# Kernel optimization log

Measured on AMD Instinct MI355X. Metric: run time of the kernel, lower is better.

## Reference

```python
import jax, jax.numpy as jnp
from jax import lax
import numpy as np

D_MODEL = 1024
BATCH = 8
SEQ = 2048
DEPTH = 2
DEC_BATCH = 128
DEC_SEQ = 1
PAST_LEN = 8192

D_POOL = D_MODEL // 4
POOL_WINDOWS = (2, 4, 8, 16)
N_POOL_GROUPS = 4
POOL_GC = D_POOL // N_POOL_GROUPS
POOL_BUF = 15
D_SGU = D_MODEL // 4
CHUNK = 128
N_SGU_GROUPS = 4
SGU_GC = D_SGU // N_SGU_GROUPS
HEAD_DIM = 64
N_HEADS = (D_MODEL // 2) // HEAD_DIM
N_KV_HEADS = 2
Q_PER_KV = N_HEADS // N_KV_HEADS
D_ATTN = N_HEADS * HEAD_DIM
D_KV = N_KV_HEADS * HEAD_DIM
WINDOW = 128
BLOCK = 128
ROPE_THETA = 10000.0
N_BRANCHES = 3
SPLIT_SIZES = (D_POOL, D_POOL, D_SGU, D_SGU, D_SGU, D_ATTN, D_KV, D_KV, D_ATTN, N_BRANCHES * D_MODEL)
D_IN = 2 * D_POOL + 3 * D_SGU + 2 * D_ATTN + 2 * D_KV + N_BRANCHES * D_MODEL
V_OFF = 2 * D_POOL + 3 * D_SGU + D_ATTN + D_KV
ALPHA = (2.0 * DEPTH) ** 0.25
BETA = (8.0 * DEPTH) ** -0.25
LN_EPS = 1e-5
NEG_INF = -1e30


def layer_norm(x, g, b):
    xf = x.astype(jnp.float32)
    mu = xf.mean(-1, keepdims=True)
    var = jnp.square(xf - mu).mean(-1, keepdims=True)
    y = (xf - mu) * lax.rsqrt(var + LN_EPS)
    return (y * g.astype(jnp.float32) + b.astype(jnp.float32)).astype(x.dtype)


def split_in(h):
    offs = np.cumsum(SPLIT_SIZES)[:-1].tolist()
    return jnp.split(h, offs, axis=-1)


def rope(x, pos):
    half = HEAD_DIM // 2
    inv = ROPE_THETA ** (-jnp.arange(half, dtype=jnp.float32) / half)
    ang = pos.astype(jnp.float32)[:, None] * inv[None, :]
    cos = jnp.cos(ang)[None, :, None, :]
    sin = jnp.sin(ang)[None, :, None, :]
    xf = x.astype(jnp.float32)
    x1, x2 = xf[..., :half], xf[..., half:]
    return jnp.concatenate([x1 * cos - x2 * sin, x2 * cos + x1 * sin], axis=-1).astype(x.dtype)


def pool_mix(xa_ext, n_hist, pos, pool_w, pool_scale):
    B, L, _ = xa_ext.shape
    T = L - n_hist
    xg = xa_ext.astype(jnp.float32).reshape(B, L, N_POOL_GROUPS, POOL_GC)
    cs = jnp.cumsum(xg, axis=1)
    outs = []
    for g, w in enumerate(POOL_WINDOWS):
        csg = cs[:, :, g]
        shifted = jnp.pad(csg, ((0, 0), (w, 0), (0, 0)))[:, :L]
        win_sum = (csg - shifted)[:, n_hist:]
        cnt = jnp.minimum(pos + 1, w).astype(jnp.float32)
        outs.append(win_sum / cnt[None, :, None] - xg[:, n_hist:, g])
    pooled = jnp.stack(outs, axis=2)
    mixed = jnp.einsum('btgc,gcd->btgd', pooled, pool_w.astype(jnp.float32)).reshape(B, T, D_POOL)
    return (mixed * pool_scale.astype(jnp.float32)).astype(xa_ext.dtype)


def sgu_spatial(v_chunks, sgu_w, sgu_b):
    tc = v_chunks.shape[2]
    mask = jnp.tril(jnp.ones((tc, tc), dtype=bool))
    w = jnp.where(mask[None], sgu_w[:, :tc, :tc], 0.0).astype(v_chunks.dtype)
    s = jnp.einsum('gts,bnsgc->bntgc', w, v_chunks)
    return s + jnp.transpose(sgu_b[:, :tc])[None, None, :, :, None].astype(v_chunks.dtype)


def sink_softmax(scores, allowed, sinks):
    scores = jnp.where(allowed, scores, NEG_INF)
    sink = sinks.astype(jnp.float32).reshape(N_KV_HEADS, Q_PER_KV, 1, 1)
    m = jnp.maximum(scores.max(-1, keepdims=True), sink)
    p = jnp.exp(scores - m)
    return p / (p.sum(-1, keepdims=True) + jnp.exp(sink - m))


def banded_window_attention(q, k, v, sinks):
    B, L = q.shape[:2]
    NB = L // BLOCK
    qb = q.reshape(B, NB, BLOCK, N_KV_HEADS, Q_PER_KV, HEAD_DIM)
    kb = k.reshape(B, NB, BLOCK, N_KV_HEADS, HEAD_DIM)
    vb = v.reshape(B, NB, BLOCK, N_KV_HEADS, HEAD_DIM)
    pad = ((0, 0), (1, 0), (0, 0), (0, 0), (0, 0))
    keys = jnp.concatenate([jnp.pad(kb, pad)[:, :NB], kb], axis=2)
    vals = jnp.concatenate([jnp.pad(vb, pad)[:, :NB], vb], axis=2)
    scores = jnp.einsum('bnqkgd,bnskd->bnkgqs', qb, keys).astype(jnp.float32) * (HEAD_DIM ** -0.5)
    blk = jnp.arange(NB, dtype=jnp.int32)[:, None] * BLOCK
    q_pos = blk + jnp.arange(BLOCK, dtype=jnp.int32)[None, :]
    k_pos = blk - BLOCK + jnp.arange(2 * BLOCK, dtype=jnp.int32)[None, :]
    diff = q_pos[:, :, None] - k_pos[:, None, :]
    allowed = (diff >= 0) & (diff <= WINDOW) & (k_pos[:, None, :] >= 0)
    probs = sink_softmax(scores, allowed[None, :, None, None], sinks)
    out = jnp.einsum('bnkgqs,bnskd->bnqkgd', probs.astype(vals.dtype), vals)
    return out.reshape(B, L, D_ATTN)


def window_decode_attention(q, keys, vals, pos, sinks):
    Bd, T = q.shape[:2]
    qg = q.reshape(Bd, T, N_KV_HEADS, Q_PER_KV, HEAD_DIM)
    scores = jnp.einsum('btkgd,bskd->bkgts', qg, keys).astype(jnp.float32) * (HEAD_DIM ** -0.5)
    k_pos = jnp.concatenate([PAST_LEN - WINDOW + jnp.arange(WINDOW, dtype=jnp.int32), pos])
    diff = pos[:, None] - k_pos[None, :]
    allowed = (diff >= 0) & (diff <= WINDOW)
    probs = sink_softmax(scores, allowed, sinks)
    out = jnp.einsum('bkgts,bskd->btkgd', probs.astype(vals.dtype), vals)
    return out.reshape(Bd, T, D_ATTN)


def merge_and_norm(x, ya, za, yb, zb, yc, zc, gates, b_gate, w_pa, w_pb, w_pc, w_out, ln_g, ln_b):
    lead = gates.shape[:-1]
    g = jax.nn.sigmoid((gates.reshape(lead + (N_BRANCHES, D_MODEL)) + b_gate).astype(jnp.float32)).astype(x.dtype)
    oa = jnp.einsum('blc,cd->bld', ya * jax.nn.silu(za), w_pa)
    ob = jnp.einsum('blc,cd->bld', yb * jax.nn.silu(zb), w_pb)
    oc = jnp.einsum('blc,cd->bld', yc * jax.nn.silu(zc), w_pc)
    merged = g[..., 0, :] * oa + g[..., 1, :] * ob + g[..., 2, :] * oc
    out = jnp.einsum('bld,de->ble', merged, w_out)
    return layer_norm(ALPHA * x + out, ln_g, ln_b)


def layer_prompt(x, w_in, b_gate, pool_w, pool_scale, sgu_ln_g, sgu_ln_b, sgu_w, sgu_b, attn_sinks,
                 w_pa, w_pb, w_pc, w_out, ln_g, ln_b):
    B, L, _ = x.shape
    pos = jnp.arange(L, dtype=jnp.int32)
    xa, za, u, v, zb, q, k, vv, zc, gates = split_in(jnp.einsum('bld,de->ble', x, w_in))
    ya = pool_mix(xa, 0, pos, pool_w, pool_scale)
    vn = layer_norm(v, sgu_ln_g, sgu_ln_b)
    yb = u * sgu_spatial(vn.reshape(B, L // CHUNK, CHUNK, N_SGU_GROUPS, SGU_GC), sgu_w, sgu_b).reshape(B, L, D_SGU)
    qr = rope(q.reshape(B, L, N_HEADS, HEAD_DIM), pos)
    kr = rope(k.reshape(B, L, N_KV_HEADS, HEAD_DIM), pos)
    vr = vv.reshape(B, L, N_KV_HEADS, HEAD_DIM)
    yc = banded_window_attention(qr, kr, vr, attn_sinks)
    y = merge_and_norm(x, ya, za, yb, zb, yc, zc, gates, b_gate, w_pa, w_pb, w_pc, w_out, ln_g, ln_b)
    return y, xa[:, L - POOL_BUF:], kr[:, L - WINDOW:], vr[:, L - WINDOW:]


def layer_sample(x, pool_buf, k_buf, v_buf, w_in, b_gate, pool_w, pool_scale, sgu_ln_g, sgu_ln_b, sgu_w, sgu_b,
                 attn_sinks, w_pa, w_pb, w_pc, w_out, ln_g, ln_b):
    Bd, T, _ = x.shape
    pos = PAST_LEN + jnp.arange(T, dtype=jnp.int32)
    xa, za, u, v, zb, q, k, vv, zc, gates = split_in(jnp.einsum('bld,de->ble', x, w_in))
    xa_ext = jnp.concatenate([pool_buf.astype(xa.dtype), xa], axis=1)
    ya = pool_mix(xa_ext, POOL_BUF, pos, pool_w, pool_scale)
    vn = layer_norm(v, sgu_ln_g, sgu_ln_b)
    yb = u * sgu_spatial(vn.reshape(Bd, 1, T, N_SGU_GROUPS, SGU_GC), sgu_w, sgu_b).reshape(Bd, T, D_SGU)
    qr = rope(q.reshape(Bd, T, N_HEADS, HEAD_DIM), pos)
    kr = rope(k.reshape(Bd, T, N_KV_HEADS, HEAD_DIM), pos)
    vr = vv.reshape(Bd, T, N_KV_HEADS, HEAD_DIM)
    keys = jnp.concatenate([k_buf.astype(kr.dtype), kr], axis=1)
    vals = jnp.concatenate([v_buf.astype(vr.dtype), vr], axis=1)
    yc = window_decode_attention(qr, keys, vals, pos, attn_sinks)
    y = merge_and_norm(x, ya, za, yb, zb, yc, zc, gates, b_gate, w_pa, w_pb, w_pc, w_out, ln_g, ln_b)
    return y, xa_ext[:, T:], keys[:, T:], vals[:, T:], vn


def setup_inputs(seed: int = 0) -> dict:
    key = jax.random.key(seed)
    ks = jax.random.split(key, 20)
    f32 = jnp.float32
    nrm = lambda k, s: jax.random.normal(k, s, dtype=f32)
    w_in = nrm(ks[5], (DEPTH, D_MODEL, D_IN)) * D_MODEL ** -0.5
    w_in = w_in.at[:, :, V_OFF:V_OFF + D_KV].multiply(BETA)
    return {
        "x_prompt": nrm(ks[0], (BATCH, SEQ, D_MODEL)),
        "x_sample": nrm(ks[1], (DEC_BATCH, DEC_SEQ, D_MODEL)),
        "state_pool": nrm(ks[2], (DEPTH, DEC_BATCH, POOL_BUF, D_POOL)),
        "cache_k_win": nrm(ks[3], (DEPTH, DEC_BATCH, WINDOW, N_KV_HEADS, HEAD_DIM)),
        "cache_v_win": nrm(ks[4], (DEPTH, DEC_BATCH, WINDOW, N_KV_HEADS, HEAD_DIM)),
        "w_in": w_in,
        "b_gate": 0.02 * nrm(ks[6], (DEPTH, N_BRANCHES, D_MODEL)),
        "pool_w": nrm(ks[7], (DEPTH, N_POOL_GROUPS, POOL_GC, POOL_GC)) * POOL_GC ** -0.5,
        "pool_scale": 1.0 + 0.1 * nrm(ks[8], (DEPTH, D_POOL)),
        "sgu_ln_g": 1.0 + 0.1 * nrm(ks[9], (DEPTH, D_SGU)),
        "sgu_ln_b": 0.02 * nrm(ks[10], (DEPTH, D_SGU)),
        "sgu_w": nrm(ks[11], (DEPTH, N_SGU_GROUPS, CHUNK, CHUNK)) * CHUNK ** -0.5,
        "sgu_b": 1.0 + 0.1 * nrm(ks[12], (DEPTH, N_SGU_GROUPS, CHUNK)),
        "attn_sinks": 0.5 * nrm(ks[13], (DEPTH, N_HEADS)),
        "w_proj_a": nrm(ks[14], (DEPTH, D_POOL, D_MODEL)) * D_POOL ** -0.5 * BETA,
        "w_proj_b": nrm(ks[15], (DEPTH, D_SGU, D_MODEL)) * D_SGU ** -0.5 * BETA,
        "w_proj_c": nrm(ks[16], (DEPTH, D_ATTN, D_MODEL)) * D_ATTN ** -0.5 * BETA,
        "w_out": nrm(ks[17], (DEPTH, D_MODEL, D_MODEL)) * D_MODEL ** -0.5 * BETA,
        "ln_g": 1.0 + 0.1 * nrm(ks[18], (DEPTH, D_MODEL)),
        "ln_b": 0.02 * nrm(ks[19], (DEPTH, D_MODEL)),
    }


def reference(x_prompt, x_sample, state_pool, cache_k_win, cache_v_win, w_in, b_gate, pool_w, pool_scale,
              sgu_ln_g, sgu_ln_b, sgu_w, sgu_b, attn_sinks, w_proj_a, w_proj_b, w_proj_c, w_out, ln_g, ln_b):
    y_p, y_s = x_prompt, x_sample
    pool_p, kp, vp, pool_s, ksm, vsm, chunk_v = [], [], [], [], [], [], []
    for l in range(DEPTH):
        lw = (w_in[l], b_gate[l], pool_w[l], pool_scale[l], sgu_ln_g[l], sgu_ln_b[l], sgu_w[l], sgu_b[l],
              attn_sinks[l], w_proj_a[l], w_proj_b[l], w_proj_c[l], w_out[l], ln_g[l], ln_b[l])
        y_p, sp, kpl, vpl = layer_prompt(y_p, *lw)
        y_s, ss, ksl, vsl, cvl = layer_sample(y_s, state_pool[l], cache_k_win[l], cache_v_win[l], *lw)
        pool_p.append(sp); kp.append(kpl); vp.append(vpl)
        pool_s.append(ss); ksm.append(ksl); vsm.append(vsl); chunk_v.append(cvl)
    new_state_pool_prompt = jnp.stack(pool_p)
    new_cache_k_win_prompt = jnp.stack(kp)
    new_cache_v_win_prompt = jnp.stack(vp)
# ... rest of the reference not shown
```

## Files before the change

kernel.hip:

```cpp
#include <hip/hip_runtime.h>
#include <hip/hip_cooperative_groups.h>
#include <cstdio>
#include <cstdint>
namespace cg = cooperative_groups;

#define LAS __attribute__((address_space(3)))
#define GAS __attribute__((address_space(1)))
typedef unsigned short bf16_t;
typedef short bf16x8 __attribute__((ext_vector_type(8)));
typedef float f32x4 __attribute__((ext_vector_type(4)));
typedef float f32x2 __attribute__((ext_vector_type(2)));
typedef float f32x16 __attribute__((ext_vector_type(16)));
typedef unsigned u32x4 __attribute__((ext_vector_type(4)));
typedef unsigned u32x2 __attribute__((ext_vector_type(2)));

constexpr int DM = 1024, NB = 8, SEQ = 2048, DEPTH = 2, DB = 128;
constexpr int MP = NB * SEQ;
constexpr int MS = DB;
constexpr int MREAL = MP + MS;
constexpr int MPAD = 16640;
constexpr int DIN = 5632, H1W = 2560, GW = 3072;
constexpr int C_XA = 0, C_ZA = 256, C_U = 512, C_V = 768, C_ZB = 1024, C_Q = 1280, C_K = 1792, C_VV = 1920, C_ZC = 2048;
constexpr float ALPHA = 1.4142135623730951f;
constexpr float LN_EPS = 1e-5f;
constexpr float LOG2E = 1.4426950408889634f;
constexpr size_t O_YP = 0, O_YS = 16777216, O_POOLP = 16908288, O_KP = 16969728, O_VP = 17231872, O_POOLS = 17494016,
                 O_KS = 18477056, O_VS = 22671360, O_CVS = 26865664;
constexpr size_t MiB = 1u << 20;
constexpr size_t WS_CTL = 0, CTL_ZERO_BYTES = 65536;
constexpr size_t WS_ROPE = 1 * MiB;
constexpr size_t WS_PWT = 2 * MiB;
constexpr size_t WS_WIN = 4 * MiB;
constexpr size_t WS_WP = 26 * MiB;
constexpr size_t WS_WOUT = 30 * MiB;
constexpr size_t WS_X1 = 34 * MiB;
constexpr size_t WS_H1 = 67 * MiB;
constexpr size_t WS_GT = 149 * MiB;
constexpr size_t WS_END = 247 * MiB;
constexpr int ROPE_N = 2049 * 32;

typedef __bf16 bf16x2_t __attribute__((ext_vector_type(2)));
__device__ __forceinline__ unsigned cvt_pk_bf16(float lo, float hi) { f32x2 v = {lo, hi}; bf16x2_t b = __builtin_convertvector(v, bf16x2_t); return __builtin_bit_cast(unsigned, b); }
__device__ __forceinline__ float bf_lo(unsigned w) { return __uint_as_float(w << 16); }
__device__ __forceinline__ float bf_hi(unsigned w) { return __uint_as_float(w & 0xffff0000u); }
__device__ __forceinline__ float bf2f(bf16_t b) { return __uint_as_float((unsigned)b << 16); }
__device__ __forceinline__ float sigmoidf_(float v) { return __builtin_amdgcn_rcpf(1.0f + __builtin_amdgcn_exp2f(-v * LOG2E)); }
__device__ __forceinline__ float siluf_(float v) { return v * sigmoidf_(v); }
__device__ __forceinline__ int opaque_tid() { int t = threadIdx.x; asm volatile("" : "+v"(t)); return t; }
__device__ __forceinline__ float wave_sum(float v) {
#pragma unroll
    for (int o = 1; o < 64; o <<= 1) v += __shfl_xor(v, o);
    return v;
}
__device__ __forceinline__ float wave_max(float v) {
#pragma unroll
    for (int o = 1; o < 64; o <<= 1) v = fmaxf(v, __shfl_xor(v, o));
    return v;
}

namespace pg8 {
#define PG8_LAS __attribute__((address_space(3)))
constexpr int BM = 256, BK = 64, HALF = 128, HTB = HALF * BK * 2, STAGE_BYTES = 8 * HTB, NXCD = 8, WGM = 8;
__host__ __device__ __forceinline__ int lds_byte(int r, int c) { const int st = (r >> 4) * 2 + (c >> 5), rr = r & 15, cc = c & 31, ob = rr * 64 + cc * 2; return st * 1024 + (ob ^ (((ob >> 9) & 1) << 5)); }
__host__ __device__ __forceinline__ void stage_rc(int b, int& R, int& C) { const int st = b / 1024, sb = b % 1024, swz = sb ^ (((sb >> 9) & 1) << 5); R = (st >> 1) * 16 + swz / 64; C = (st & 1) * 32 + (swz % 64) / 2; }
__host__ __device__ __forceinline__ int perm32(int rho) { const int n = rho >> 4, i = rho & 15; return 8 * (i >> 2) + 4 * n + (i & 3); }

struct Unit { int pm, pn; };
struct Gemm { const bf16_t* A; const bf16_t* Bt; int M, N, K; };

struct StaticOrder {
    int nM, nN, nwg, G, c;
    __host__ __device__ void init(int M, int N, int G_, int c_) { nM = M / BM; nN = N / BM; nwg = nM * nN; G = G_; c = c_; }
    __host__ __device__ bool next(int i, Unit& u) const {
        const long L = (long)i * G + c; if (L >= nwg) return false;
        int wgid = (int)L; { const int q = nwg / NXCD, r = nwg % NXCD, xcd = wgid % NXCD, off = wgid / NXCD; wgid = (xcd < r ? xcd * (q + 1) : r * (q + 1) + (xcd - r) * q) + off; }
        const int nig = WGM * nN, gid = wgid / nig, fm = gid * WGM, gsz = (nM - fm) < WGM ? (nM - fm) : WGM;
        u.pm = fm + ((wgid % nig) % gsz); u.pn = (wgid % nig) / gsz; return true;
    }
    __device__ __forceinline__ void a_ready(const Unit&) const {}
    __device__ __forceinline__ void done(const Unit&) const {}
};


struct EpiInProj {
    static constexpr bool PERM = true, AFTER_DRAIN = false, HAS_MID = false;
    bf16_t* H1; bf16_t* GT; const float* bgate; const float* ropec; const float* ropes;
    __device__ __forceinline__ void mid(f32x4 (&)[2][2][4][2], const Unit&, int, int, int, int, int) const {}
    __device__ __forceinline__ void operator()(const f32x4 (&acc)[2][2][4][2], const Unit& u, int wr, int wc, int fr, int fq) const {
        int row0 = u.pm * BM + wr * 64 + fr;
        asm volatile("" : "+v"(row0));
        if (u.pn >= 10) {
            const int colg = (u.pn - 10) * BM + wc * 32 + 8 * fq;
            f32x4 bv[2][2];
#pragma unroll
            for (int bj = 0; bj < 2; ++bj)
#pragma unroll
                for (int n = 0; n < 2; ++n) bv[bj][n] = *(const f32x4*)(bgate + colg + bj * HALF + 4 * n);
#pragma unroll
            for (int ai = 0; ai < 2; ++ai)
#pragma unroll
                for (int m = 0; m < 4; ++m) { bf16_t* rowp = GT + (size_t)(row0 + ai * HALF + m * 16) * GW + colg;
#pragma unroll
                    for (int bj = 0; bj < 2; ++bj) { const f32x4 v0 = acc[ai][bj][m][0] + bv[bj][0], v1 = acc[ai][bj][m][1] + bv[bj][1];
                        u32x4 w; w.x = cvt_pk_bf16(sigmoidf_(v0[0]), sigmoidf_(v0[1])); w.y = cvt_pk_bf16(sigmoidf_(v0[2]), sigmoidf_(v0[3]));
                        w.z = cvt_pk_bf16(sigmoidf_(v1[0]), sigmoidf_(v1[1])); w.w = cvt_pk_bf16(sigmoidf_(v1[2]), sigmoidf_(v1[3]));
                        *(u32x4*)(rowp + bj * HALF) = w; } }
        } else {
            const int colt = u.pn * BM;
            const bool anyrope = (u.pn >= 5 && u.pn <= 7);
            const int d0 = 16 * (wc & 1) + 4 * fq;
#pragma unroll
            for (int ai = 0; ai < 2; ++ai)
#pragma unroll
                for (int m = 0; m < 4; ++m) { const int row = row0 + ai * HALF + m * 16; bf16_t* rowp = H1 + (size_t)row * H1W + colt;
                    f32x4 c4 = (f32x4){1.f, 1.f, 1.f, 1.f}, s4 = (f32x4){0.f, 0.f, 0.f, 0.f};
                    if (anyrope) { const int pidx = row < MP ? (row & (SEQ - 1)) : 2048; c4 = *(const f32x4*)(ropec + pidx * 32 + d0); s4 = *(const f32x4*)(ropes + pidx * 32 + d0); }
#pragma unroll
                    for (int bj = 0; bj < 2; ++bj) {
                        const bool rp = (u.pn == 5 || u.pn == 6 || (u.pn == 7 && bj == 0));
                        const f32x4 x1 = acc[ai][bj][m][0], x2 = acc[ai][bj][m][1];
                        if (rp) {
                            const f32x4 y1 = x1 * c4 - x2 * s4, y2 = x2 * c4 + x1 * s4;
                            bf16_t* hp = rowp + bj * HALF + 64 * (wc >> 1) + d0;
                            u32x2 a; a.x = cvt_pk_bf16(y1[0], y1[1]); a.y = cvt_pk_bf16(y1[2], y1[3]);
                            u32x2 b; b.x = cvt_pk_bf16(y2[0], y2[1]); b.y = cvt_pk_bf16(y2[2], y2[3]);
                            *(u32x2*)hp = a; *(u32x2*)(hp + 32) = b;
                        } else {
                            u32x4 w; w.x = cvt_pk_bf16(x1[0], x1[1]); w.y = cvt_pk_bf16(x1[2], x1[3]); w.z = cvt_pk_bf16(x2[0], x2[1]); w.w = cvt_pk_bf16(x2[2], x2[3]);
                            *(u32x4*)(rowp + bj * HALF + wc * 32 + 8 * fq) = w;
                        }
                    }
                    asm volatile("" ::: "memory"); }
        }
    }
};

struct EpiMerge {
    static constexpr bool PERM = true, AFTER_DRAIN = false, HAS_MID = true;
    bf16_t* O; const bf16_t* GT;
    __device__ __forceinline__ void mid(f32x4 (&acc)[2][2][4][2], const Unit& u, int wr, int wc, int fr, int fq, int which) const {
        int row0 = u.pm * BM + wr * 64 + fr, col0 = u.pn * BM + wc * 32 + 8 * fq;
        asm volatile("" : "+v"(row0), "+v"(col0));
#pragma unroll
        for (int ai = 0; ai < 2; ++ai)
#pragma unroll
            for (int m = 0; m < 4; ++m) { const bf16_t* gp = GT + (size_t)(row0 + ai * HALF + m * 16) * GW + which * DM + col0;
#pragma unroll
                for (int bj = 0; bj < 2; ++bj) { const u32x4 ga = *(const u32x4*)(gp + bj * HALF), gb = *(const u32x4*)(gp + DM + bj * HALF);
                    f32x4 r0, r1;
                    r0[0] = bf_lo(ga.x) * __builtin_amdgcn_rcpf(fmaxf(bf_lo(gb.x), 1e-30f)); r0[1] = bf_hi(ga.x) * __builtin_amdgcn_rcpf(fmaxf(bf_hi(gb.x), 1e-30f));
                    r0[2] = bf_lo(ga.y) * __builtin_amdgcn_rcpf(fmaxf(bf_lo(gb.y), 1e-30f)); r0[3] = bf_hi(ga.y) * __builtin_amdgcn_rcpf(fmaxf(bf_hi(gb.y), 1e-30f));
                    r1[0] = bf_lo(ga.z) * __builtin_amdgcn_rcpf(fmaxf(bf_lo(gb.z), 1e-30f)); r1[1] = bf_hi(ga.z) * __builtin_amdgcn_rcpf(fmaxf(bf_hi(gb.z), 1e-30f));
// ... 432 lines not shown
#pragma unroll
            for (int g4 = 0; g4 < 4; ++g4) {
                const int c0 = 32 * ct + 8 * g4 + 4 * hi;
                const u32x2 uu = *(const u32x2*)(hrow + C_U + g * 64 + c0), zz = *(const u32x2*)(hrow + C_ZB + g * 64 + c0);
                const float y0 = bf_lo(uu.x) * (acc[ct][4 * g4 + 0] + sb) * siluf_(bf_lo(zz.x)), y1 = bf_hi(uu.x) * (acc[ct][4 * g4 + 1] + sb) * siluf_(bf_hi(zz.x));
                const float y2 = bf_lo(uu.y) * (acc[ct][4 * g4 + 2] + sb) * siluf_(bf_lo(zz.y)), y3 = bf_hi(uu.y) * (acc[ct][4 * g4 + 3] + sb) * siluf_(bf_hi(zz.y));
                u32x2 w; w.x = cvt_pk_bf16(y0, y1); w.y = cvt_pk_bf16(y2, y3);
                *(u32x2*)(grow + c0) = w;
            }
    }
    __syncthreads();
}

constexpr int XA_STRIDE = 528;
__device__ __forceinline__ void pool_unit(LAS unsigned char* sm, int b, int n, const bf16_t* H1, bf16_t* G, const LayerW& L, float* outP) {
    const int tid = opaque_tid(), lane = tid & 63, wave = __builtin_amdgcn_readfirstlane(tid >> 6), r32 = lane & 31, hi = lane >> 5;
    const int m0 = b * SEQ + n * 128;
    for (int c = tid; c < 143 * 32; c += NTHR) {
        const int i = c >> 5, ch = c & 31;
        u32x4 v = (u32x4){0u, 0u, 0u, 0u};
        if (!(n == 0 && i < 15)) v = *(const u32x4*)(H1 + (size_t)(m0 - 15 + i) * H1W + C_XA + ch * 8);
        *(LAS u32x4*)(sm + i * XA_STRIDE + ch * 16) = v;
        if (outP != nullptr && n == 15 && i >= 128) {
            const size_t o = ((size_t)b * 15 + (i - 128)) * 256 + ch * 8;
            *(f32x4*)(outP + o) = (f32x4){bf_lo(v.x), bf_hi(v.x), bf_lo(v.y), bf_hi(v.y)}; *(f32x4*)(outP + o + 4) = (f32x4){bf_lo(v.z), bf_hi(v.z), bf_lo(v.w), bf_hi(v.w)};
        }
    }
    __syncthreads();
    const int g = wave >> 1, th = wave & 1, wg = 2 << g;
#pragma unroll 1
    for (int ti = 0; ti < 2; ++ti) {
        const int tt = 2 * th + ti, t = 32 * tt + r32, pos = 128 * n + t;
        const float invc = 1.0f / (float)((pos + 1 < wg) ? (pos + 1) : wg);
        f32x16 acc[2]; acc[0] = f32x16{}; acc[1] = f32x16{};
#pragma unroll 1
        for (int ks = 0; ks < 4; ++ks) {
            const int c0 = g * 64 + 16 * ks + 8 * hi;
            const LAS unsigned char* xp = sm + (t + 15) * XA_STRIDE + c0 * 2;
            const u32x4 self = *(const LAS u32x4*)xp;
            float sum[8];
            sum[0] = bf_lo(self.x); sum[1] = bf_hi(self.x); sum[2] = bf_lo(self.y); sum[3] = bf_hi(self.y); sum[4] = bf_lo(self.z); sum[5] = bf_hi(self.z); sum[6] = bf_lo(self.w); sum[7] = bf_hi(self.w);
#pragma unroll 1
            for (int jj = 1; jj < wg; ++jj) {
                const u32x4 v = *(const LAS u32x4*)(xp - jj * XA_STRIDE);
                sum[0] += bf_lo(v.x); sum[1] += bf_hi(v.x); sum[2] += bf_lo(v.y); sum[3] += bf_hi(v.y); sum[4] += bf_lo(v.z); sum[5] += bf_hi(v.z); sum[6] += bf_lo(v.w); sum[7] += bf_hi(v.w);
            }
            u32x4 pw;
            pw.x = cvt_pk_bf16(sum[0] * invc - bf_lo(self.x), sum[1] * invc - bf_hi(self.x)); pw.y = cvt_pk_bf16(sum[2] * invc - bf_lo(self.y), sum[3] * invc - bf_hi(self.y));
            pw.z = cvt_pk_bf16(sum[4] * invc - bf_lo(self.z), sum[5] * invc - bf_hi(self.z)); pw.w = cvt_pk_bf16(sum[6] * invc - bf_lo(self.w), sum[7] * invc - bf_hi(self.w));
            const bf16x8 pf = __builtin_bit_cast(bf16x8, pw);
#pragma unroll
            for (int dt = 0; dt < 2; ++dt) {
                const bf16x8 af = *(const bf16x8*)(L.PWT + ((size_t)(g * 64 + 32 * dt + r32)) * 64 + 16 * ks + 8 * hi);
                acc[dt] = __builtin_amdgcn_mfma_f32_32x32x16_bf16(af, pf, acc[dt], 0, 0, 0);
            }
        }
        const bf16_t* hrow = H1 + (size_t)(m0 + t) * H1W;
        bf16_t* grow = G + (size_t)(m0 + t) * DM + g * 64;
#pragma unroll
        for (int dt = 0; dt < 2; ++dt)
#pragma unroll
            for (int g4 = 0; g4 < 4; ++g4) {
                const int d0 = 32 * dt + 8 * g4 + 4 * hi;
                const f32x4 ps = *(const f32x4*)(L.pool_scale + g * 64 + d0);
                const u32x2 zz = *(const u32x2*)(hrow + C_ZA + g * 64 + d0);
                const float y0 = acc[dt][4 * g4 + 0] * ps[0] * siluf_(bf_lo(zz.x)), y1 = acc[dt][4 * g4 + 1] * ps[1] * siluf_(bf_hi(zz.x));
                const float y2 = acc[dt][4 * g4 + 2] * ps[2] * siluf_(bf_lo(zz.y)), y3 = acc[dt][4 * g4 + 3] * ps[3] * siluf_(bf_hi(zz.y));
                u32x2 w; w.x = cvt_pk_bf16(y0, y1); w.y = cvt_pk_bf16(y2, y3);
                *(u32x2*)(grow + d0) = w;
            }
    }
    __syncthreads();
}

__device__ __forceinline__ void sample_unit(LAS unsigned char* sm, int bs, const bf16_t* H1, bf16_t* G, const LayerW& L, float* outPoolS, float* outKS, float* outVS, float* outCV) {
    const int tid = opaque_tid(), lane = tid & 63, wave = __builtin_amdgcn_readfirstlane(tid >> 6);
    const int m = MP + bs;
    LAS float* hrow = (LAS float*)sm;
    LAS float* pl = hrow + 2560;
    LAS float* sc = pl + 256;
    for (int c = tid; c < H1W; c += NTHR) hrow[c] = bf2f(H1[(size_t)m * H1W + c]);
    __syncthreads();
    bf16_t* grow = G + (size_t)m * DM;
    if (tid < 256) {
        const int g = tid >> 6, wg = 2 << g;
        const float xa = hrow[C_XA + tid];
        float s = xa;
        const float* pb = L.state_pool + (size_t)bs * 15 * 256 + tid;
        for (int j = 0; j < wg - 1; ++j) s += pb[(size_t)(14 - j) * 256];
        pl[tid] = s / (float)wg - xa;
        outPoolS[((size_t)bs * 15 + 14) * 256 + tid] = xa;
    } else {
        const int ch = tid - 256, g = ch >> 6;
        const f32x4 xv = *(const LAS f32x4*)(hrow + C_V + 4 * lane);
        const float mean = wave_sum((xv[0] + xv[1]) + (xv[2] + xv[3])) * (1.f / 256.f);
        const f32x4 dv = xv - mean;
        const float var = wave_sum((dv[0] * dv[0] + dv[1] * dv[1]) + (dv[2] * dv[2] + dv[3] * dv[3])) * (1.f / 256.f);
        const float rstd = 1.0f / sqrtf(var + LN_EPS);
        const float vn = (hrow[C_V + ch] - mean) * rstd * L.sgu_g[ch] + L.sgu_b_ln[ch];
        outCV[(size_t)bs * 256 + ch] = vn;
        const float sv = L.sgu_w[(size_t)g * 128 * 128] * vn + L.sgu_b[g * 128];
        const float yb = hrow[C_U + ch] * sv * siluf_(hrow[C_ZB + ch]);
        grow[256 + ch] = (bf16_t)(cvt_pk_bf16(yb, 0.f) & 0xffffu);
    }
    {
        const int key = tid & 127, hq = tid >> 7, kvh = hq >> 1;
        const float* kp = L.cache_k + (((size_t)bs * 128 + key) * 2 + kvh) * 64;
        const LAS float* q0 = hrow + C_Q + (2 * hq) * 64; const LAS float* q1 = q0 + 64;
        float s0 = 0.f, s1 = 0.f;
#pragma unroll 4
        for (int d = 0; d < 64; d += 4) { const f32x4 kv = *(const f32x4*)(kp + d);
            s0 += kv[0] * q0[d] + kv[1] * q0[d + 1] + kv[2] * q0[d + 2] + kv[3] * q0[d + 3];
            s1 += kv[0] * q1[d] + kv[1] * q1[d + 1] + kv[2] * q1[d + 2] + kv[3] * q1[d + 3]; }
        sc[(2 * hq) * 132 + key] = s0 * 0.125f; sc[(2 * hq + 1) * 132 + key] = s1 * 0.125f;
        if (tid < 8) { const LAS float* q = hrow + C_Q + tid * 64; const LAS float* kn = hrow + C_K + (tid >> 2) * 64; float s = 0.f;
            for (int d = 0; d < 64; ++d) s += q[d] * kn[d];
            sc[tid * 132 + 128] = s * 0.125f; }
        if (tid < 128) { outKS[((size_t)bs * 128 + 127) * 128 + tid] = hrow[C_K + tid]; outVS[((size_t)bs * 128 + 127) * 128 + tid] = hrow[C_VV + tid]; }
    }
    __syncthreads();
    if (tid < 256) {
        const int g = tid >> 6, d = tid & 63;
        const float* pw = L.pool_w + (size_t)g * 64 * 64 + d;
        float s = 0.f;
#pragma unroll 8
        for (int c = 0; c < 64; ++c) s += pl[g * 64 + c] * pw[(size_t)c * 64];
        const float ya = s * L.pool_scale[tid] * siluf_(hrow[C_ZA + tid]);
        grow[tid] = (bf16_t)(cvt_pk_bf16(ya, 0.f) & 0xffffu);
    }
    {
        const int hd = wave;
        const float a0 = sc[hd * 132 + lane], a1 = sc[hd * 132 + 64 + lane], a2 = (lane == 0) ? sc[hd * 132 + 128] : -INFINITY;
        const float sink = L.sinks[hd];
        const float mx = fmaxf(wave_max(fmaxf(fmaxf(a0, a1), a2)), sink);
        const float p0 = __expf(a0 - mx), p1 = __expf(a1 - mx), p2 = (lane == 0) ? __expf(a2 - mx) : 0.f;
        const float den = wave_sum(p0 + p1 + p2) + __expf(sink - mx);
        const float inv = 1.0f / den;
        sc[hd * 132 + lane] = p0 * inv; sc[hd * 132 + 64 + lane] = p1 * inv; if (lane == 0) sc[hd * 132 + 128] = p2 * inv;
    }
    __syncthreads();
    {
        const int hd = wave, kvh = hd >> 2, d = lane;
        const float* vp = L.cache_v + ((size_t)bs * 128 * 2 + kvh) * 64 + d;
        float o = 0.f;
#pragma unroll 8
        for (int key = 0; key < 128; ++key) o += sc[hd * 132 + key] * vp[(size_t)key * 128];
        o += sc[hd * 132 + 128] * hrow[C_VV + kvh * 64 + d];
        const float yc = o * siluf_(hrow[C_ZC + hd * 64 + d]);
        grow[512 + hd * 64 + d] = (bf16_t)(cvt_pk_bf16(yc, 0.f) & 0xffffu);
    }
    __syncthreads();
}

__device__ __forceinline__ void ln_rows(const float* T, const float* lg, const float* lb, bf16_t* X1, float* out, int layer, int bid, int ngw) {
    const int tid = opaque_tid(), lane = tid & 63, gw = bid * NWAVES + __builtin_amdgcn_readfirstlane(tid >> 6);
    f32x4 g4[4], b4[4];
#pragma unroll
    for (int j = 0; j < 4; ++j) { g4[j] = *(const f32x4*)(lg + 4 * lane + 256 * j); b4[j] = *(const f32x4*)(lb + 4 * lane + 256 * j); }
    for (int row = gw; row < MREAL; row += ngw) {
        const float* tr = T + (size_t)row * DM + 4 * lane;
        f32x4 v[4]; float s = 0.f;
#pragma unroll
        for (int j = 0; j < 4; ++j) { v[j] = *(const f32x4*)(tr + 256 * j); s += (v[j][0] + v[j][1]) + (v[j][2] + v[j][3]); }
        const float mean = wave_sum(s) * (1.f / DM); float s2 = 0.f;
#pragma unroll
        for (int j = 0; j < 4; ++j) { v[j] = v[j] - mean; s2 += (v[j][0] * v[j][0] + v[j][1] * v[j][1]) + (v[j][2] * v[j][2] + v[j][3] * v[j][3]); }
        const float rstd = 1.0f / sqrtf(wave_sum(s2) * (1.f / DM) + LN_EPS);
        if (layer == 0) {
            bf16_t* xo = X1 + (size_t)row * DM + 4 * lane;
#pragma unroll
            for (int j = 0; j < 4; ++j) { const f32x4 y = v[j] * rstd * g4[j] + b4[j]; u32x2 w; w.x = cvt_pk_bf16(y[0], y[1]); w.y = cvt_pk_bf16(y[2], y[3]); *(u32x2*)(xo + 256 * j) = w; }
        } else {
            float* yo = (row < MP ? out + O_YP + (size_t)row * DM : out + O_YS + (size_t)(row - MP) * DM) + 4 * lane;
#pragma unroll
            for (int j = 0; j < 4; ++j) *(f32x4*)(yo + 256 * j) = v[j] * rstd * g4[j] + b4[j];
        }
    }
}

typedef const Args __attribute__((address_space(4)))* KArgsP;
__device__ __forceinline__ KArgsP kargs() { KArgsP p = (KArgsP)__builtin_amdgcn_kernarg_segment_ptr(); asm volatile("" : "+s"(p)); return p; }

__global__ void __launch_bounds__(NTHR, 2) mk_fwd(Args args) {
    __shared__ __attribute__((aligned(16))) unsigned char smem[LDS_BYTES];
    LAS unsigned char* lds = (LAS unsigned char*)smem;
    const int G = gridDim.x, bid = blockIdx.x;
    for (int u = threadIdx.x; u < (LDS_BYTES - LDSCTL_OFF) / 4; u += NTHR) ((LAS unsigned*)(lds + LDSCTL_OFF))[u] = 0u;
    __syncthreads();
    XcdBarrier bar = xcd_barrier_post((unsigned*)(args.ws + WS_CTL) + 1024, (volatile LAS unsigned*)(lds + LDSCTL_OFF + 64));
#ifdef USE_CG_SYNC
#define GRID_BAR() cg::this_grid().sync()
#else
#define GRID_BAR() xcd_barrier(bar)
#endif
    const int ngw = G * NWAVES;

    {
        KArgsP ap = kargs();
        unsigned char* ws = ap->ws; float* out = ap->out;
        float* ropec = (float*)(ws + WS_ROPE); float* ropes = ropec + ROPE_N;
        bf16_t* PWT = (bf16_t*)(ws + WS_PWT);
        bf16_t* WIN = (bf16_t*)(ws + WS_WIN); bf16_t* WP = (bf16_t*)(ws + WS_WP); bf16_t* WOUT = (bf16_t*)(ws + WS_WOUT);
        bf16_t* XG = (bf16_t*)out;
        const float* x_prompt = ap->in[0]; const float* x_sample = ap->in[1];
        const int tid = opaque_tid(), lane = tid & 63, wave = __builtin_amdgcn_readfirstlane(tid >> 6), gw = bid * NWAVES + wave;
        LAS float* scr = (LAS float*)(lds + wave * 16384);
        for (int it = gw; it < 2 * 3840; it += ngw) {
            const int l = it / 3840; int r = it % 3840;
            if (r < 2816) { p0_transpose_item<true>(ap->in[5] + (size_t)l * DM * DIN, DIN, WIN + (size_t)l * DIN * DM, DM, 0, scr, r, lane); continue; } r -= 2816;
            if (r < 128) { p0_transpose_item<false>(ap->in[14] + (size_t)l * 256 * DM, DM, WP + (size_t)l * DM * DM, DM, 0, scr, r, lane); continue; } r -= 128;
            if (r < 128) { p0_transpose_item<false>(ap->in[15] + (size_t)l * 256 * DM, DM, WP + (size_t)l * DM * DM, DM, 256, scr, r, lane); continue; } r -= 128;
            if (r < 256) { p0_transpose_item<false>(ap->in[16] + (size_t)l * 512 * DM, DM, WP + (size_t)l * DM * DM, DM, 512, scr, r, lane); continue; } r -= 256;
            p0_transpose_item<false>(ap->in[17] + (size_t)l * DM * DM, DM, WOUT + (size_t)l * DM * DM, DM, 0, scr, r, lane);
        }
        for (int row = gw; row < MPAD; row += ngw) {
            bf16_t* xo = XG + (size_t)row * DM + 4 * lane;
            if (row < MREAL) {
                const float* xr = (row < MP ? x_prompt + (size_t)row * DM : x_sample + (size_t)(row - MP) * DM) + 4 * lane;
#pragma unroll
                for (int j = 0; j < 4; ++j) { const f32x4 v = *(const f32x4*)(xr + 256 * j); u32x2 w; w.x = cvt_pk_bf16(v[0], v[1]); w.y = cvt_pk_bf16(v[2], v[3]); *(u32x2*)(xo + 256 * j) = w; }
            } else {
#pragma unroll
                for (int j = 0; j < 4; ++j) *(u32x2*)(xo + 256 * j) = (u32x2){0u, 0u};
            }
        }
        const int gt = bid * NTHR + tid, ngt = G * NTHR;
        for (int e = gt; e < ROPE_N; e += ngt) { const int pi = e >> 5, i = e & 31; const float pos = (pi < 2048) ? (float)pi : 8192.0f; const float ang = pos * ap->inv[i];
            float s, c; sincos_acc(ang, s, c); ropec[e] = c; ropes[e] = s; }
        for (int e = gt; e < 2 * 4 * 64 * 64; e += ngt) { const int c = e & 63, d = (e >> 6) & 63, lg = e >> 12;
            PWT[e] = (bf16_t)(cvt_pk_bf16(ap->in[7][((size_t)lg * 64 + c) * 64 + d], 0.f) & 0xffffu); }
        for (int e = gt; e < 2 * 128 * 127 * 32; e += ngt) { const int q = e % (127 * 32), lb = e / (127 * 32);
            const size_t so = ((size_t)lb * 128 + 1) * 128 + (size_t)q * 4, dof = (size_t)lb * 128 * 128 + (size_t)q * 4;
            *(f32x4*)(out + O_KS + dof) = *(const f32x4*)(ap->in[3] + so); *(f32x4*)(out + O_VS + dof) = *(const f32x4*)(ap->in[4] + so); }
        for (int e = gt; e < 2 * 128 * 14 * 64; e += ngt) { const int q = e % (14 * 64), lb = e / (14 * 64);
            *(f32x4*)(out + O_POOLS + (size_t)lb * 15 * 256 + (size_t)q * 4) = *(const f32x4*)(ap->in[2] + ((size_t)lb * 15 + 1) * 256 + (size_t)q * 4); }
    }
    GRID_BAR();

    {
#ifndef NO_P1
        {
            KArgsP ap = kargs(); unsigned char* ws = ap->ws;
            const bf16_t* Xin = (0 == 0) ? (const bf16_t*)ap->out : (const bf16_t*)(ws + WS_X1);
            pg8::Gemm g{Xin, (const bf16_t*)(ws + WS_WIN) + (size_t)0 * DIN * DM, MPAD, DIN, DM}; pg8::StaticOrder S; S.init(MPAD, DIN, G, bid);
            pg8::EpiInProj E{(bf16_t*)(ws + WS_H1), (bf16_t*)(ws + WS_GT), ap->in[6] + (size_t)0 * 3 * DM, (const float*)(ws + WS_ROPE), (const float*)(ws + WS_ROPE) + ROPE_N};
            pg8::gemm_phase<pg8::EpiInProj, pg8::StaticOrder, true, true>(lds, g, S, E);
        }
#endif
        GRID_BAR();
        {
            KArgsP ap = kargs(); unsigned char* ws = ap->ws; float* out = ap->out;
            const bf16_t* H1 = (const bf16_t*)(ws + WS_H1); bf16_t* XG = (bf16_t*)out;
            LayerW L;
            L.bgate = nullptr; L.pool_w = ap->in[7] + (size_t)0 * 4 * 64 * 64; L.pool_scale = ap->in[8] + (size_t)0 * 256;
            L.sgu_g = ap->in[9] + (size_t)0 * 256; L.sgu_b_ln = ap->in[10] + (size_t)0 * 256; L.sgu_w = ap->in[11] + (size_t)0 * 4 * 128 * 128; L.sgu_b = ap->in[12] + (size_t)0 * 4 * 128;
            L.sinks = ap->in[13] + (size_t)0 * 8; L.ln_g = nullptr; L.ln_b = nullptr;
            L.state_pool = ap->in[2] + (size_t)0 * 128 * 15 * 256; L.cache_k = ap->in[3] + (size_t)0 * 128 * 128 * 128; L.cache_v = ap->in[4] + (size_t)0 * 128 * 128 * 128;
            L.Win_t = nullptr; L.Wp_t = nullptr; L.Wout_t = nullptr; L.PWT = (const bf16_t*)(ws + WS_PWT) + (size_t)0 * 4 * 64 * 64;
            for (int ui = bid; ui < 640; ui += G) {
#ifndef NO_ATT
                if (ui < 256) { const int kvh = ui & 1, bn = ui >> 1; att_unit(lds, bn >> 4, bn & 15, kvh, H1, XG, L.sinks, out + O_KP + (size_t)0 * 8 * 128 * 128, out + O_VP + (size_t)0 * 8 * 128 * 128); }
                else
#endif
#ifndef NO_SGU
                if (ui < 384) { if (ui >= 256) { const int bn = ui - 256; sgu_unit(lds, bn >> 4, bn & 15, H1, XG, L); } }
                else
#endif
#ifndef NO_POOL
                if (ui < 512) { if (ui >= 384) { const int bn = ui - 384; pool_unit(lds, bn >> 4, bn & 15, H1, XG, L, out + O_POOLP + (size_t)0 * 8 * 15 * 256); } }
                else
#endif
#ifndef NO_SAMPLE
                if (ui >= 512) { const int bs = ui - 512; sample_unit(lds, bs, H1, XG, L, out + O_POOLS + (size_t)0 * 128 * 15 * 256, out + O_KS + (size_t)0 * 128 * 128 * 128, out + O_VS + (size_t)0 * 128 * 128 * 128, out + O_CVS + (size_t)0 * 128 * 256); }
#endif
                {}
            }
        }
        GRID_BAR();
#ifndef NO_P3
        {
            KArgsP ap = kargs(); unsigned char* ws = ap->ws;
            pg8::Gemm g{(const bf16_t*)ap->out, (const bf16_t*)(ws + WS_WP) + (size_t)0 * DM * DM, MPAD, DM, DM}; pg8::StaticOrder S; S.init(MPAD, DM, G, bid);
            pg8::EpiMerge E{(bf16_t*)(ws + WS_H1), (const bf16_t*)(ws + WS_GT)};
            pg8::gemm_phase<pg8::EpiMerge, pg8::StaticOrder, true, true>(lds, g, S, E);
        }
#endif
        GRID_BAR();
#ifndef NO_P4
        {
            KArgsP ap = kargs(); unsigned char* ws = ap->ws;
            pg8::Gemm g{(const bf16_t*)(ws + WS_H1), (const bf16_t*)(ws + WS_WOUT) + (size_t)0 * DM * DM, MPAD, DM, DM}; pg8::StaticOrder S; S.init(MPAD, DM, G, bid);
            pg8::EpiOut E{(float*)(ws + WS_GT), ap->in[0], ap->in[1], (const bf16_t*)(ws + WS_X1), 0};
            pg8::gemm_phase<pg8::EpiOut, pg8::StaticOrder, true, true>(lds, g, S, E);
        }
#endif
        GRID_BAR();
        {
            KArgsP ap = kargs(); unsigned char* ws = ap->ws;
            ln_rows((const float*)(ws + WS_GT), ap->in[18] + (size_t)0 * DM, ap->in[19] + (size_t)0 * DM, (bf16_t*)(ws + WS_X1), ap->out, 0, bid, ngw);
        }
        if (0 + 1 < DEPTH) GRID_BAR();
    }
    {
#ifndef NO_P1
        {
            KArgsP ap = kargs(); unsigned char* ws = ap->ws;
            const bf16_t* Xin = (1 == 0) ? (const bf16_t*)ap->out : (const bf16_t*)(ws + WS_X1);
            pg8::Gemm g{Xin, (const bf16_t*)(ws + WS_WIN) + (size_t)1 * DIN * DM, MPAD, DIN, DM}; pg8::StaticOrder S; S.init(MPAD, DIN, G, bid);
            pg8::EpiInProj E{(bf16_t*)(ws + WS_H1), (bf16_t*)(ws + WS_GT), ap->in[6] + (size_t)1 * 3 * DM, (const float*)(ws + WS_ROPE), (const float*)(ws + WS_ROPE) + ROPE_N};
            pg8::gemm_phase<pg8::EpiInProj, pg8::StaticOrder, true, true>(lds, g, S, E);
        }
#endif
        GRID_BAR();
        {
            KArgsP ap = kargs(); unsigned char* ws = ap->ws; float* out = ap->out;
            const bf16_t* H1 = (const bf16_t*)(ws + WS_H1); bf16_t* XG = (bf16_t*)out;
            LayerW L;
            L.bgate = nullptr; L.pool_w = ap->in[7] + (size_t)1 * 4 * 64 * 64; L.pool_scale = ap->in[8] + (size_t)1 * 256;
            L.sgu_g = ap->in[9] + (size_t)1 * 256; L.sgu_b_ln = ap->in[10] + (size_t)1 * 256; L.sgu_w = ap->in[11] + (size_t)1 * 4 * 128 * 128; L.sgu_b = ap->in[12] + (size_t)1 * 4 * 128;
            L.sinks = ap->in[13] + (size_t)1 * 8; L.ln_g = nullptr; L.ln_b = nullptr;
            L.state_pool = ap->in[2] + (size_t)1 * 128 * 15 * 256; L.cache_k = ap->in[3] + (size_t)1 * 128 * 128 * 128; L.cache_v = ap->in[4] + (size_t)1 * 128 * 128 * 128;
            L.Win_t = nullptr; L.Wp_t = nullptr; L.Wout_t = nullptr; L.PWT = (const bf16_t*)(ws + WS_PWT) + (size_t)1 * 4 * 64 * 64;
            for (int ui = bid; ui < 640; ui += G) {
#ifndef NO_ATT
                if (ui < 256) { const int kvh = ui & 1, bn = ui >> 1; att_unit(lds, bn >> 4, bn & 15, kvh, H1, XG, L.sinks, out + O_KP + (size_t)1 * 8 * 128 * 128, out + O_VP + (size_t)1 * 8 * 128 * 128); }
                else
#endif
#ifndef NO_SGU
                if (ui < 384) { if (ui >= 256) { const int bn = ui - 256; sgu_unit(lds, bn >> 4, bn & 15, H1, XG, L); } }
                else
#endif
#ifndef NO_POOL
                if (ui < 512) { if (ui >= 384) { const int bn = ui - 384; pool_unit(lds, bn >> 4, bn & 15, H1, XG, L, out + O_POOLP + (size_t)1 * 8 * 15 * 256); } }
                else
#endif
#ifndef NO_SAMPLE
                if (ui >= 512) { const int bs = ui - 512; sample_unit(lds, bs, H1, XG, L, out + O_POOLS + (size_t)1 * 128 * 15 * 256, out + O_KS + (size_t)1 * 128 * 128 * 128, out + O_VS + (size_t)1 * 128 * 128 * 128, out + O_CVS + (size_t)1 * 128 * 256); }
#endif
                {}
            }
        }
        GRID_BAR();
#ifndef NO_P3
        {
            KArgsP ap = kargs(); unsigned char* ws = ap->ws;
            pg8::Gemm g{(const bf16_t*)ap->out, (const bf16_t*)(ws + WS_WP) + (size_t)1 * DM * DM, MPAD, DM, DM}; pg8::StaticOrder S; S.init(MPAD, DM, G, bid);
            pg8::EpiMerge E{(bf16_t*)(ws + WS_H1), (const bf16_t*)(ws + WS_GT)};
            pg8::gemm_phase<pg8::EpiMerge, pg8::StaticOrder, true, true>(lds, g, S, E);
        }
#endif
        GRID_BAR();
#ifndef NO_P4
        {
            KArgsP ap = kargs(); unsigned char* ws = ap->ws;
            pg8::Gemm g{(const bf16_t*)(ws + WS_H1), (const bf16_t*)(ws + WS_WOUT) + (size_t)1 * DM * DM, MPAD, DM, DM}; pg8::StaticOrder S; S.init(MPAD, DM, G, bid);
            pg8::EpiOut E{(float*)(ws + WS_GT), ap->in[0], ap->in[1], (const bf16_t*)(ws + WS_X1), 1};
            pg8::gemm_phase<pg8::EpiOut, pg8::StaticOrder, true, true>(lds, g, S, E);
        }
#endif
        GRID_BAR();
        {
            KArgsP ap = kargs(); unsigned char* ws = ap->ws;
            ln_rows((const float*)(ws + WS_GT), ap->in[18] + (size_t)1 * DM, ap->in[19] + (size_t)1 * DM, (bf16_t*)(ws + WS_X1), ap->out, 1, bid, ngw);
        }
        if (1 + 1 < DEPTH) GRID_BAR();
    }
#undef GRID_BAR
    if (kargs()->use_cg != 0) { cg::this_grid().sync(); }
}

extern "C" void kernel_launch(void* const* d_in, const int* in_sizes, int n_in, void* d_out, int out_size, void* d_ws, size_t ws_size, hipStream_t stream) {
    static int grid = 0;
    if (grid == 0) {
        if (n_in != 20 || ws_size < WS_END) { fprintf(stderr, "kernel_launch: unexpected n_in %d / ws %zu\n", n_in, ws_size); grid = -1; return; }
        int dev = 0, cus = 0, per_cu = 0;
        if (hipGetDevice(&dev) != hipSuccess || hipDeviceGetAttribute(&cus, hipDeviceAttributeMultiprocessorCount, dev) != hipSuccess) { grid = -1; return; }
        if (hipOccupancyMaxActiveBlocksPerMultiprocessor(&per_cu, (const void*)mk_fwd, NTHR, 0) != hipSuccess || per_cu < 1) { fprintf(stderr, "kernel_launch: occupancy query says %d\n", per_cu); (void)hipGetLastError(); grid = -1; return; }
        grid = cus;
        if (grid > cus * per_cu) grid = cus * per_cu;
    }
    if (grid < 0) return;
    (void)hipMemsetAsync((char*)d_ws + WS_CTL, 0, CTL_ZERO_BYTES, stream);
    Args a{};
    for (int i = 0; i < 20; ++i) a.in[i] = (const float*)d_in[i];
    a.out = (float*)d_out; a.ws = (unsigned char*)d_ws;
    for (int i = 0; i < 32; ++i) a.inv[i] = (float)pow(10000.0, -(double)i / 32.0);
    a.use_cg = 0; a.pad = 0;
    void* kargs[] = {&a};
    hipError_t e = hipLaunchCooperativeKernel((const void*)mk_fwd, dim3(grid), dim3(NTHR), kargs, 0, stream);
    if (e != hipSuccess) fprintf(stderr, "cooperative launch failed: %s (grid %d)\n", hipGetErrorString(e), grid);
}
```

Measured before the change: 1.076 ms.

## Split sample rows out of merge and output GEMMs into a split-K MFMA path

The merge and output-projection GEMMs now cover only the prompt rows instead of the padded row count, and the 128 decode-sample rows go through a separate small kernel. That kernel splits K across 8 waves, tiles 32x16 outputs per unit, and reduces the partial sums in LDS. This avoids wasting full-size GEMM tiles on the padding past the sample rows. It also adds REP_Px macros that wrap each phase in a repeat loop for profiling; they default to 1.

```diff
diff --git a/kernel.hip b/kernel.hip
--- a/kernel.hip
+++ b/kernel.hip
@@ -1,3 +1,21 @@
+#ifndef REP_P0
+#define REP_P0 1
+#endif
+#ifndef REP_P1
+#define REP_P1 1
+#endif
+#ifndef REP_P2
+#define REP_P2 1
+#endif
+#ifndef REP_P3
+#define REP_P3 1
+#endif
+#ifndef REP_P4
+#define REP_P4 1
+#endif
+#ifndef REP_P5
+#define REP_P5 1
+#endif
 #include <hip/hip_runtime.h>
 #include <hip/hip_cooperative_groups.h>
 #include <cstdio>
@@ -736,6 +754,45 @@
     __syncthreads();
 }
 
+
+template <int MODE>
+__device__ __forceinline__ void sample_gemm(LAS unsigned char* sm, int unit, const bf16_t* A, const bf16_t* Bt, const bf16_t* GT, bf16_t* MGo, float* T, const float* xs, const bf16_t* X1, int layer) {
+    const int tid = opaque_tid(), lane = tid & 63, wave = __builtin_amdgcn_readfirstlane(tid >> 6), fr = lane & 15, fq = lane >> 4;
+    const int rg = unit >> 6, cg = unit & 63, row0 = MP + rg * 32, col0 = cg * 16;
+    const bf16_t* ap = A + (size_t)(row0 + fr) * DM + wave * 128 + fq * 8;
+    const bf16_t* bp = Bt + (size_t)(col0 + fr) * DM + wave * 128 + fq * 8;
+    bf16x8 af[2][4], bf[4];
+#pragma unroll
+    for (int ks = 0; ks < 4; ++ks) { bf[ks] = *(const bf16x8*)(bp + ks * 32);
+#pragma unroll
+        for (int m = 0; m < 2; ++m) af[m][ks] = *(const bf16x8*)(ap + (size_t)m * 16 * DM + ks * 32); }
+    f32x4 acc[2]; acc[0] = (f32x4){0.f, 0.f, 0.f, 0.f}; acc[1] = (f32x4){0.f, 0.f, 0.f, 0.f};
+#pragma unroll
+    for (int ks = 0; ks < 4; ++ks)
+#pragma unroll
+        for (int m = 0; m < 2; ++m) acc[m] = __builtin_amdgcn_mfma_f32_16x16x32_bf16(bf[ks], af[m][ks], acc[m], 0, 0, 0);
+    LAS float* red = (LAS float*)sm;
+#pragma unroll
+    for (int m = 0; m < 2; ++m) {
+        f32x4 v = acc[m];
+        if (MODE == 0) { const int seg = wave < 2 ? 0 : (wave < 4 ? 1 : 2);
+            const u32x2 g = *(const u32x2*)(GT + (size_t)(row0 + 16 * m + fr) * GW + seg * DM + col0 + 4 * fq);
+            v[0] *= bf_lo(g.x); v[1] *= bf_hi(g.x); v[2] *= bf_lo(g.y); v[3] *= bf_hi(g.y); }
+        *(LAS f32x4*)(red + ((wave * 2 + m) * 16 + fr) * 16 + 4 * fq) = v;
+    }
+    __syncthreads();
+    {
+        const int r = tid >> 4, c = tid & 15;
+        float s = 0.f;
+#pragma unroll
+        for (int w = 0; w < 8; ++w) s += red[((w * 2 + (r >> 4)) * 16 + (r & 15)) * 16 + c];
+        const size_t o = (size_t)(row0 + r) * DM + col0 + c;
+        if (MODE == 0) MGo[o] = (bf16_t)(cvt_pk_bf16(s, 0.f) & 0xffffu);
+        else { const float x = (layer == 0) ? xs[(size_t)(rg * 32 + r) * DM + col0 + c] : bf2f(X1[o]); T[o] = ALPHA * x + s; }
+    }
+    __syncthreads();
+}
+
 __device__ __forceinline__ void ln_rows(const float* T, const float* lg, const float* lb, bf16_t* X1, float* out, int layer, int bid, int ngw) {
     const int tid = opaque_tid(), lane = tid & 63, gw = bid * NWAVES + __builtin_amdgcn_readfirstlane(tid >> 6);
     f32x4 g4[4], b4[4];
@@ -779,7 +836,8 @@
 #endif
     const int ngw = G * NWAVES;
 
-    {
+#pragma unroll 1
+    for (int rep = 0; rep < REP_P0; ++rep) {
         KArgsP ap = kargs();
         unsigned char* ws = ap->ws; float* out = ap->out;
         float* ropec = (float*)(ws + WS_ROPE); float* ropes = ropec + ROPE_N;
@@ -823,7 +881,8 @@
 
     {
 #ifndef NO_P1
-        {
+#pragma unroll 1
+        for (int rep = 0; rep < REP_P1; ++rep) {
             KArgsP ap = kargs(); unsigned char* ws = ap->ws;
             const bf16_t* Xin = (0 == 0) ? (const bf16_t*)ap->out : (const bf16_t*)(ws + WS_X1);
             pg8::Gemm g{Xin, (const bf16_t*)(ws + WS_WIN) + (size_t)0 * DIN * DM, MPAD, DIN, DM}; pg8::StaticOrder S; S.init(MPAD, DIN, G, bid);
@@ -832,7 +891,8 @@
         }
 #endif
         GRID_BAR();
-        {
+#pragma unroll 1
+        for (int rep = 0; rep < REP_P2; ++rep) {
             KArgsP ap = kargs(); unsigned char* ws = ap->ws; float* out = ap->out;
             const bf16_t* H1 = (const bf16_t*)(ws + WS_H1); bf16_t* XG = (bf16_t*)out;
             LayerW L;
@@ -862,24 +922,29 @@
         }
         GRID_BAR();
 #ifndef NO_P3
-        {
+#pragma unroll 1
+        for (int rep = 0; rep < REP_P3; ++rep) {
             KArgsP ap = kargs(); unsigned char* ws = ap->ws;
-            pg8::Gemm g{(const bf16_t*)ap->out, (const bf16_t*)(ws + WS_WP) + (size_t)0 * DM * DM, MPAD, DM, DM}; pg8::StaticOrder S; S.init(MPAD, DM, G, bid);
+            pg8::Gemm g{(const bf16_t*)ap->out, (const bf16_t*)(ws + WS_WP) + (size_t)0 * DM * DM, MP, DM, DM}; pg8::StaticOrder S; S.init(MP, DM, G, bid);
             pg8::EpiMerge E{(bf16_t*)(ws + WS_H1), (const bf16_t*)(ws + WS_GT)};
             pg8::gemm_phase<pg8::EpiMerge, pg8::StaticOrder, true, true>(lds, g, S, E);
+            for (int su = bid; su < 256; su += G) sample_gemm<0>(lds, su, (const bf16_t*)ap->out, (const bf16_t*)(ws + WS_WP) + (size_t)0 * DM * DM, (const bf16_t*)(ws + WS_GT), (bf16_t*)(ws + WS_H1), nullptr, nullptr, nullptr, 0);
         }
 #endif
         GRID_BAR();
 #ifndef NO_P4
-        {
+#pragma unroll 1
+        for (int rep = 0; rep < REP_P4; ++rep) {
             KArgsP ap = kargs(); unsigned char* ws = ap->ws;
-            pg8::Gemm g{(const bf16_t*)(ws + WS_H1), (const bf16_t*)(ws + WS_WOUT) + (size_t)0 * DM * DM, MPAD, DM, DM}; pg8::StaticOrder S; S.init(MPAD, DM, G, bid);
+            pg8::Gemm g{(const bf16_t*)(ws + WS_H1), (const bf16_t*)(ws + WS_WOUT) + (size_t)0 * DM * DM, MP, DM, DM}; pg8::StaticOrder S; S.init(MP, DM, G, bid);
             pg8::EpiOut E{(float*)(ws + WS_GT), ap->in[0], ap->in[1], (const bf16_t*)(ws + WS_X1), 0};
             pg8::gemm_phase<pg8::EpiOut, pg8::StaticOrder, true, true>(lds, g, S, E);
+            for (int su = bid; su < 256; su += G) sample_gemm<1>(lds, su, (const bf16_t*)(ws + WS_H1), (const bf16_t*)(ws + WS_WOUT) + (size_t)0 * DM * DM, nullptr, nullptr, (float*)(ws + WS_GT), ap->in[1], (const bf16_t*)(ws + WS_X1), 0);
         }
 #endif
         GRID_BAR();
-        {
+#pragma unroll 1
+        for (int rep = 0; rep < REP_P5; ++rep) {
             KArgsP ap = kargs(); unsigned char* ws = ap->ws;
             ln_rows((const float*)(ws + WS_GT), ap->in[18] + (size_t)0 * DM, ap->in[19] + (size_t)0 * DM, (bf16_t*)(ws + WS_X1), ap->out, 0, bid, ngw);
         }
@@ -887,7 +952,8 @@
     }
     {
 #ifndef NO_P1
-        {
+#pragma unroll 1
+        for (int rep = 0; rep < REP_P1; ++rep) {
             KArgsP ap = kargs(); unsigned char* ws = ap->ws;
             const bf16_t* Xin = (1 == 0) ? (const bf16_t*)ap->out : (const bf16_t*)(ws + WS_X1);
             pg8::Gemm g{Xin, (const bf16_t*)(ws + WS_WIN) + (size_t)1 * DIN * DM, MPAD, DIN, DM}; pg8::StaticOrder S; S.init(MPAD, DIN, G, bid);
@@ -896,7 +962,8 @@
         }
 #endif
         GRID_BAR();
-        {
+#pragma unroll 1
+        for (int rep = 0; rep < REP_P2; ++rep) {
             KArgsP ap = kargs(); unsigned char* ws = ap->ws; float* out = ap->out;
             const bf16_t* H1 = (const bf16_t*)(ws + WS_H1); bf16_t* XG = (bf16_t*)out;
             LayerW L;
@@ -926,24 +993,29 @@
         }
         GRID_BAR();
 #ifndef NO_P3
-        {
+#pragma unroll 1
+        for (int rep = 0; rep < REP_P3; ++rep) {
             KArgsP ap = kargs(); unsigned char* ws = ap->ws;
-            pg8::Gemm g{(const bf16_t*)ap->out, (const bf16_t*)(ws + WS_WP) + (size_t)1 * DM * DM, MPAD, DM, DM}; pg8::StaticOrder S; S.init(MPAD, DM, G, bid);
+            pg8::Gemm g{(const bf16_t*)ap->out, (const bf16_t*)(ws + WS_WP) + (size_t)1 * DM * DM, MP, DM, DM}; pg8::StaticOrder S; S.init(MP, DM, G, bid);
             pg8::EpiMerge E{(bf16_t*)(ws + WS_H1), (const bf16_t*)(ws + WS_GT)};
             pg8::gemm_phase<pg8::EpiMerge, pg8::StaticOrder, true, true>(lds, g, S, E);
+            for (int su = bid; su < 256; su += G) sample_gemm<0>(lds, su, (const bf16_t*)ap->out, (const bf16_t*)(ws + WS_WP) + (size_t)1 * DM * DM, (const bf16_t*)(ws + WS_GT), (bf16_t*)(ws + WS_H1), nullptr, nullptr, nullptr, 1);
         }
 #endif
         GRID_BAR();
 #ifndef NO_P4
-        {
+#pragma unroll 1
+        for (int rep = 0; rep < REP_P4; ++rep) {
             KArgsP ap = kargs(); unsigned char* ws = ap->ws;
-            pg8::Gemm g{(const bf16_t*)(ws + WS_H1), (const bf16_t*)(ws + WS_WOUT) + (size_t)1 * DM * DM, MPAD, DM, DM}; pg8::StaticOrder S; S.init(MPAD, DM, G, bid);
+            pg8::Gemm g{(const bf16_t*)(ws + WS_H1), (const bf16_t*)(ws + WS_WOUT) + (size_t)1 * DM * DM, MP, DM, DM}; pg8::StaticOrder S; S.init(MP, DM, G, bid);
             pg8::EpiOut E{(float*)(ws + WS_GT), ap->in[0], ap->in[1], (const bf16_t*)(ws + WS_X1), 1};
             pg8::gemm_phase<pg8::EpiOut, pg8::StaticOrder, true, true>(lds, g, S, E);
+            for (int su = bid; su < 256; su += G) sample_gemm<1>(lds, su, (const bf16_t*)(ws + WS_H1), (const bf16_t*)(ws + WS_WOUT) + (size_t)1 * DM * DM, nullptr, nullptr, (float*)(ws + WS_GT), ap->in[1], (const bf16_t*)(ws + WS_X1), 1);
         }
 #endif
         GRID_BAR();
-        {
+#pragma unroll 1
+        for (int rep = 0; rep < REP_P5; ++rep) {
             KArgsP ap = kargs(); unsigned char* ws = ap->ws;
             ln_rows((const float*)(ws + WS_GT), ap->in[18] + (size_t)1 * DM, ap->in[19] + (size_t)1 * DM, (bf16_t*)(ws + WS_X1), ap->out, 1, bid, ngw);
         }
```

Result: faster. 956.3 us (-11.2%).
